# Kernel tuning notes

Measured on AMD Instinct MI355X. Metric: run time of the kernel, lower is better.

The kernel has to match this reference:

```python
"""One layer of a hybrid diffusion / flow-matching backbone over latent tokens, with an un-noised context prefix.

Each layer has two sub-layers that share the residual stream.
  1. A token-mixer sub-layer with parallel head groups (Hymba style). One combined input projection
     feeds two mixers: 12 grouped-query attention heads and 4 Fourier channel groups. Their outputs
     are concatenated and sent through one output projection.
  2. A squared-ReLU MLP.
Both sub-layers use pre-RMSNorm, adaLN shift/scale/gate and plain residual adds. A final RMSNorm is applied.

Inputs:
  x     (BATCH, SEQ, D_MODEL)      noisy latent tokens (flattened grid, GRID_W columns)
  c     (BATCH, D_MODEL)           conditioning vector
  ctx   (BATCH, CTX_LEN, D_MODEL)  context token sequence
  c_ctx (D_MODEL,)                 learned constant conditioning vector for context tokens
  per-layer weights stacked over DEPTH
Output:
  (BATCH, SEQ, D_MODEL) latent stream after the final RMSNorm.
"""
import jax, jax.numpy as jnp
from jax import lax

D_MODEL = 2048
BATCH = 4
SEQ = 2048
DEPTH = 1

GRID_W = 64
CTX_LEN = 256
HEAD_DIM = 128
N_Q_HEADS = 12
N_KV_HEADS = 4
Q_PER_KV = N_Q_HEADS // N_KV_HEADS
N_FOURIER_GROUPS = 4
FOURIER_GROUP_DIM = 128
ATTN_WIDTH = N_Q_HEADS * HEAD_DIM
KV_WIDTH = N_KV_HEADS * HEAD_DIM
FOURIER_WIDTH = N_FOURIER_GROUPS * FOURIER_GROUP_DIM
IN_WIDTH = ATTN_WIDTH + 2 * KV_WIDTH + FOURIER_WIDTH
MIX_WIDTH = ATTN_WIDTH + FOURIER_WIDTH
D_FF = 4 * D_MODEL
Q_BLOCK = 128
ROPE_THETA = 10000.0
ROPE_AXIS_DIM = HEAD_DIM // 2
N_MOD = 6
EPS = 1e-6


def rmsnorm(x, g):
    xf = x.astype(jnp.float32)
    y = xf * lax.rsqrt(jnp.mean(xf * xf, axis=-1, keepdims=True) + EPS)
    return (y * g.astype(jnp.float32)).astype(x.dtype)


def modulate(h, shift, scale):
    return h * (1.0 + scale) + shift


def axial_rope_tables(rows):
    t = jnp.arange(rows * GRID_W)
    row = (t // GRID_W).astype(jnp.float32)
    col = (t % GRID_W).astype(jnp.float32)
    inv = ROPE_THETA ** (-jnp.arange(0, ROPE_AXIS_DIM, 2, dtype=jnp.float32) / ROPE_AXIS_DIM)
    ang_r = row[:, None, None] * inv
    ang_c = col[:, None, None] * inv
    return (jnp.cos(ang_r), jnp.sin(ang_r), jnp.cos(ang_c), jnp.sin(ang_c))


def rotate(x, cos, sin):
    half = x.shape[-1] // 2
    x1, x2 = x[..., :half], x[..., half:]
    return jnp.concatenate([x1 * cos - x2 * sin, x2 * cos + x1 * sin], axis=-1)


def apply_axial_rope(x, tabs):
    cr, sr, cc, sc = tabs
    xf = x.astype(jnp.float32)
    y = jnp.concatenate([rotate(xf[..., :ROPE_AXIS_DIM], cr, sr),
                         rotate(xf[..., ROPE_AXIS_DIM:], cc, sc)], axis=-1)
    return y.astype(x.dtype)


def heads(t, n):
    return t.reshape(t.shape[:-1] + (n, HEAD_DIM))


def gqa_scores_out(qblk, k_f, v_f):
    s = jnp.einsum('bqkgd,bnkd->bkgqn', qblk.astype(jnp.float32), k_f) * (HEAD_DIM ** -0.5)
    p = jax.nn.softmax(s, axis=-1)
    return jnp.einsum('bkgqn,bnkd->bqkgd', p, v_f)


def latent_attention(q, k, v, kc, vc):
    B, S = q.shape[0], q.shape[1]
    nblk = S // Q_BLOCK
    k_f = jnp.concatenate([kc, k], axis=1).astype(jnp.float32)
    v_f = jnp.concatenate([vc, v], axis=1).astype(jnp.float32)
    qb = q.reshape(B, nblk, Q_BLOCK, N_KV_HEADS, Q_PER_KV, HEAD_DIM)
    qb = jnp.moveaxis(qb, 1, 0)
    out = lax.map(lambda qblk: gqa_scores_out(qblk, k_f, v_f), qb)
    out = jnp.moveaxis(out, 0, 1).reshape(B, S, ATTN_WIDTH)
    return out.astype(q.dtype)


def context_attention(qc, kc, vc):
    B, L = qc.shape[0], qc.shape[1]
    qb = qc.reshape(B, L, N_KV_HEADS, Q_PER_KV, HEAD_DIM)
    o = gqa_scores_out(qb, kc.astype(jnp.float32), vc.astype(jnp.float32))
    return o.reshape(B, L, ATTN_WIDTH).astype(qc.dtype)


def fourier_mix(u, w_f):
    B, N = u.shape[0], u.shape[1]
    ug = u.reshape(B, N, N_FOURIER_GROUPS, FOURIER_GROUP_DIM).astype(jnp.float32)
    f = jnp.fft.fft2(ug, axes=(1, 3), norm='ortho').real
    y = jnp.einsum('bngc,gcd->bngd', f, w_f.astype(jnp.float32))
    return y.reshape(B, N, FOURIER_WIDTH).astype(u.dtype)


def split_proj(p):
    q = p[..., :ATTN_WIDTH]
    k = p[..., ATTN_WIDTH:ATTN_WIDTH + KV_WIDTH]
    v = p[..., ATTN_WIDTH + KV_WIDTH:ATTN_WIDTH + 2 * KV_WIDTH]
    u = p[..., ATTN_WIDTH + 2 * KV_WIDTH:]
    return q, k, v, u


def sq_relu_mlp(h, w1, w2):
    a = jax.nn.relu(h @ w1)
    return (a * a) @ w2


def hybrid_layer(x, ctx, mod_lat, mod_ctx, g1, w_in, q_g, k_g, w_f, w_out, g2, w1, w2, tabs, update_ctx):
    sh1, sc1, gt1, sh2, sc2, gt2 = jnp.split(mod_lat, N_MOD, axis=-1)
    csh1, csc1, cgt1, csh2, csc2, cgt2 = jnp.split(mod_ctx, N_MOD, axis=-1)

    hc = modulate(rmsnorm(ctx, g1), csh1, csc1)
    if update_ctx:
        qc, kc, vc, uc = split_proj(hc @ w_in)
    else:
        kv = hc @ w_in[:, ATTN_WIDTH:ATTN_WIDTH + 2 * KV_WIDTH]
        kc, vc = kv[..., :KV_WIDTH], kv[..., KV_WIDTH:]
    kc = rmsnorm(heads(kc, N_KV_HEADS), k_g)
    vc = heads(vc, N_KV_HEADS)

    h = modulate(rmsnorm(x, g1), sh1, sc1)
    q, k, v, u = split_proj(h @ w_in)
    q = apply_axial_rope(rmsnorm(heads(q, N_Q_HEADS), q_g), tabs)
    k = apply_axial_rope(rmsnorm(heads(k, N_KV_HEADS), k_g), tabs)
    v = heads(v, N_KV_HEADS)
    attn = latent_attention(q, k, v, kc, vc)
    four = fourier_mix(u, w_f)
    x = x + gt1 * (jnp.concatenate([attn, four], axis=-1) @ w_out)

    h2 = modulate(rmsnorm(x, g2), sh2, sc2)
    x = x + gt2 * sq_relu_mlp(h2, w1, w2)

    if update_ctx:
        qc = rmsnorm(heads(qc, N_Q_HEADS), q_g)
        attn_c = context_attention(qc, kc, vc)
        four_c = fourier_mix(uc, w_f)
        ctx = ctx + cgt1 * (jnp.concatenate([attn_c, four_c], axis=-1) @ w_out)
        hc2 = modulate(rmsnorm(ctx, g2), csh2, csc2)
        ctx = ctx + cgt2 * sq_relu_mlp(hc2, w1, w2)
    return x, ctx


def setup_inputs(seed: int = 0) -> dict:
    key = jax.random.key(seed)
    ks = jax.random.split(key, 16)
    f32 = jnp.float32
    n = lambda k, shape, s: jax.random.normal(k, shape, f32) * s
    return {
        "x": n(ks[0], (BATCH, SEQ, D_MODEL), 1.0),
        "c": n(ks[1], (BATCH, D_MODEL), 1.0),
        "ctx": n(ks[2], (BATCH, CTX_LEN, D_MODEL), 1.0),
        "c_ctx": n(ks[3], (D_MODEL,), 1.0),
        "w_ada": n(ks[4], (DEPTH, D_MODEL, N_MOD * D_MODEL), D_MODEL ** -0.5),
        "b_ada": n(ks[5], (DEPTH, N_MOD * D_MODEL), 0.02),
        "norm1_g": 1.0 + n(ks[6], (DEPTH, D_MODEL), 0.02),
        "w_in": n(ks[7], (DEPTH, D_MODEL, IN_WIDTH), D_MODEL ** -0.5),
        "q_norm_g": 1.0 + n(ks[8], (DEPTH, HEAD_DIM), 0.02),
        "k_norm_g": 1.0 + n(ks[9], (DEPTH, HEAD_DIM), 0.02),
        "w_fourier": n(ks[10], (DEPTH, N_FOURIER_GROUPS, FOURIER_GROUP_DIM, FOURIER_GROUP_DIM), FOURIER_GROUP_DIM ** -0.5),
        "w_out": n(ks[11], (DEPTH, MIX_WIDTH, D_MODEL), MIX_WIDTH ** -0.5),
        "norm2_g": 1.0 + n(ks[12], (DEPTH, D_MODEL), 0.02),
        "w_mlp1": n(ks[13], (DEPTH, D_MODEL, D_FF), D_MODEL ** -0.5),
        "w_mlp2": n(ks[14], (DEPTH, D_FF, D_MODEL), D_FF ** -0.5),
        "final_norm_g": 1.0 + n(ks[15], (D_MODEL,), 0.02),
    }


def reference(x, c, ctx, c_ctx, w_ada, b_ada, norm1_g, w_in, q_norm_g, k_norm_g, w_fourier,
              w_out, norm2_g, w_mlp1, w_mlp2, final_norm_g):
    ROWS = x.shape[1] // GRID_W
    tabs = axial_rope_tables(ROWS)
    silu_c = jax.nn.silu(c)
    silu_cc = jax.nn.silu(c_ctx)
    for layer in range(DEPTH):
        mod_lat = (silu_c @ w_ada[layer] + b_ada[layer])[:, None, :]
        mod_ctx = (silu_cc @ w_ada[layer] + b_ada[layer])[None, None, :]
        x, ctx = hybrid_layer(x, ctx, mod_lat, mod_ctx, norm1_g[layer], w_in[layer],
                              q_norm_g[layer], k_norm_g[layer], w_fourier[layer], w_out[layer],
                              norm2_g[layer], w_mlp1[layer], w_mlp2[layer], tabs,
                              update_ctx=(layer < DEPTH - 1))
    return rmsnorm(x, final_norm_g)
```

## Files before the change

### kernel.hip

```cpp
#include <hip/hip_runtime.h>
#include <hip/hip_bf16.h>
#include <hip/hip_cooperative_groups.h>
#include <cstdio>
#include <cstdint>
namespace cg = cooperative_groups;

#define LAS __attribute__((address_space(3)))
typedef unsigned short bf16_t;
typedef short bf16x8 __attribute__((ext_vector_type(8)));
typedef short s16x4 __attribute__((ext_vector_type(4)));
typedef float f32x4 __attribute__((ext_vector_type(4)));
typedef float f32x16 __attribute__((ext_vector_type(16)));
typedef unsigned u32x4 __attribute__((ext_vector_type(4)));
typedef unsigned u32x2 __attribute__((ext_vector_type(2)));

constexpr int DM = 2048, NB = 4, SEQ = 2048, CTXL = 256, HD = 128, NQH = 12, NKVH = 4;
constexpr int AW = 1536, KVW = 512, FW = 512, INW = 3072, DFF = 8192, NMOD6 = 6 * DM;
constexpr int MTOK = NB * SEQ, MCTX = NB * CTXL, SKV = SEQ + CTXL;
constexpr float EPS = 1e-6f;

constexpr size_t MiB = 1u << 20;
constexpr size_t WS_MOD = 0;
constexpr size_t WS_GT = 1 * MiB;
constexpr size_t WS_WIN = 2 * MiB;
constexpr size_t WS_WOUT = 14 * MiB;
constexpr size_t WS_W1 = 22 * MiB;
constexpr size_t WS_W2 = 54 * MiB;
constexpr size_t WS_DFT = 86 * MiB;
constexpr size_t WS_H2 = 102 * MiB;
constexpr size_t WS_H = 134 * MiB;
constexpr size_t WS_Q = 170 * MiB;
constexpr size_t WS_K = 194 * MiB;
constexpr size_t WS_V = 203 * MiB;
constexpr size_t WS_U = 212 * MiB;
constexpr size_t WS_ZT = 220 * MiB;
constexpr size_t WS_MIX = 236 * MiB;
constexpr size_t WS_A1 = 134 * MiB;
constexpr size_t WS_END = 268 * MiB;

constexpr int LDS_BYTES = 131072 + 1024;

struct Params { const float* in[16]; float* out; unsigned char* ws; };
enum { I_X = 0, I_C, I_CTX, I_CCTX, I_WADA, I_BADA, I_G1, I_WIN, I_QG, I_KG, I_WF, I_WOUT, I_G2, I_W1, I_W2, I_GF };

__device__ __forceinline__ unsigned cvt_pk_bf16(float lo, float hi) { unsigned r; asm("v_cvt_pk_bf16_f32 %0, %1, %2" : "=v"(r) : "v"(lo), "v"(hi)); return r; }
__device__ __forceinline__ float bf2f(bf16_t v) { return __uint_as_float(((unsigned)v) << 16); }
__device__ __forceinline__ bf16_t f2bf(float f) { return (bf16_t)(cvt_pk_bf16(f, 0.f) & 0xffffu); }
__device__ __forceinline__ float wave_sum(float v) {
#pragma unroll
    for (int o = 1; o < 64; o <<= 1) v += __shfl_xor(v, o);
    return v;
}
#define LDS_WAIT() asm volatile("s_waitcnt lgkmcnt(0)" ::: "memory")

constexpr int BM = 256, BK = 64, HALF = 128, HTB = HALF * BK * 2, NXCD = 8, WGM = 8;
__device__ __forceinline__ int lds_byte(int r, int c) { const int st = (r >> 4) * 2 + (c >> 5), rr = r & 15, cc = c & 31, ob = rr * 64 + cc * 2; return st * 1024 + (ob ^ (((ob >> 9) & 1) << 5)); }
__device__ __forceinline__ void stage_rc(int b, int& R, int& C) { const int st = b / 1024, sb = b % 1024, swz = sb ^ (((sb >> 9) & 1) << 5); R = (st >> 1) * 16 + swz / 64; C = (st & 1) * 32 + (swz % 64) / 2; }
__device__ __forceinline__ int perm32(int rho) { const int n = rho >> 4, i = rho & 15; return 8 * (i >> 2) + 4 * n + (i & 3); }

struct Unit { int pm, pn; const char* a; const char* b; };
enum { G_IN = 0, G_F1, G_F2, G_OUT, G_UP, G_DOWN };

__device__ __forceinline__ void remap_tile(int L, int nM, int nN, int& pm, int& pn) {
    const int nwg = nM * nN; int wgid = L;
    { const int q = nwg / NXCD, r = nwg % NXCD, xcd = wgid % NXCD, off = wgid / NXCD; wgid = (xcd < r ? xcd * (q + 1) : r * (q + 1) + (xcd - r) * q) + off; }
    const int nig = WGM * nN, gid = wgid / nig, fm = gid * WGM, gsz = (nM - fm) < WGM ? (nM - fm) : WGM;
    pm = fm + ((wgid % nig) % gsz); pn = (wgid % nig) / gsz;
}

__device__ __forceinline__ bool get_unit(const unsigned char* ws, int mode, int i, int G, int c, Unit& u) {
    const long L = (long)i * G + c;
    switch (mode) {
    case G_IN: {
        if (L >= 400) return false;
        if (L < 384) remap_tile((int)L, 32, 12, u.pm, u.pn);
        else { const int idx = (int)L - 384; u.pm = 32 + (idx >> 2); u.pn = 6 + (idx & 3); }
        u.a = (const char*)ws + WS_H + (size_t)u.pm * 256 * DM * 2; u.b = (const char*)ws + WS_WIN + (size_t)u.pn * 256 * DM * 2; return true; }
    case G_F1: {
        if (L >= 128) return false;
        const int g = (int)L >> 5; u.pm = g; u.pn = (int)L & 31;
        u.a = (const char*)ws + WS_GT + (size_t)g * 256 * 128 * 2; u.b = (const char*)ws + WS_U + ((size_t)u.pn * 256 * FW + g * 128) * 2; return true; }
    case G_F2: {
        if (L >= 64) return false;
        const int b = (int)L >> 4, pm = ((int)L >> 1) & 7, pn = (int)L & 1; u.pm = b * 8 + pm; u.pn = pn;
        u.a = (const char*)ws + WS_DFT + (size_t)pm * 256 * 4096 * 2; u.b = (const char*)ws + WS_ZT + ((size_t)(b * 512 + pn * 256) * 4096) * 2; return true; }
    case G_OUT: {
        if (L >= 256) return false;
        remap_tile((int)L, 32, 8, u.pm, u.pn);
        u.a = (const char*)ws + WS_MIX + (size_t)u.pm * 256 * DM * 2; u.b = (const char*)ws + WS_WOUT + (size_t)u.pn * 256 * DM * 2; return true; }
    case G_UP: {
        if (L >= 1024) return false;
        remap_tile((int)L, 32, 32, u.pm, u.pn);
        u.a = (const char*)ws + WS_H2 + (size_t)u.pm * 256 * DM * 2; u.b = (const char*)ws + WS_W1 + (size_t)u.pn * 256 * DM * 2; return true; }
    default: {
        if (L >= 256) return false;
        remap_tile((int)L, 32, 8, u.pm, u.pn);
        u.a = (const char*)ws + WS_A1 + (size_t)u.pm * 256 * DFF * 2; u.b = (const char*)ws + WS_W2 + (size_t)u.pn * 256 * DFF * 2; return true; }
    }
}

__device__ __forceinline__ void gemm_epilogue(const Params& P, int mode, const f32x4 (&acc)[2][2][4][2], const Unit& u, int wr, int wc, int fr, int fq) {
    unsigned char* ws = P.ws;
    if (mode == G_OUT || mode == G_DOWN) {
        const float* resid = (mode == G_OUT) ? P.in[I_X] : P.out;
        const float* gate = (const float*)(ws + WS_MOD) + (size_t)(u.pm >> 3) * NMOD6 + (mode == G_OUT ? 2 * DM : 5 * DM);
        const int col0 = u.pn * 256 + wc * 32 + 4 * fq;
        f32x4 gv[2][2];
#pragma unroll
        for (int bj = 0; bj < 2; ++bj)
#pragma unroll
            for (int n = 0; n < 2; ++n) gv[bj][n] = *(const f32x4*)(gate + col0 + bj * HALF + n * 16);
#pragma unroll
        for (int ai = 0; ai < 2; ++ai)
#pragma unroll
            for (int m = 0; m < 4; ++m) {
                const size_t off = (size_t)(u.pm * 256 + ai * HALF + wr * 64 + m * 16 + fr) * DM + col0;
#pragma unroll
                for (int bj = 0; bj < 2; ++bj)
#pragma unroll
                    for (int n = 0; n < 2; ++n) {
                        const f32x4 r = *(const f32x4*)(resid + off + bj * HALF + n * 16);
                        *(f32x4*)(P.out + off + bj * HALF + n * 16) = r + gv[bj][n] * acc[ai][bj][m][n];
                    }
            }
        return;
    }
    bf16_t* base; size_t ld, aistride;
    if (mode == G_IN) {
        const int pm = u.pm, pn = u.pn;
        if (pn < 6) { base = (bf16_t*)(ws + WS_Q) + (size_t)pm * 256 * AW + pn * 256; ld = AW; }
        else if (pn < 10) {
            const size_t krow0 = (pm < 32) ? (size_t)(pm >> 3) * SKV + CTXL + (size_t)(pm & 7) * 256 : (size_t)(pm - 32) * SKV;
            base = (bf16_t*)(ws + (pn < 8 ? WS_K : WS_V)) + krow0 * KVW + ((pn - 6) & 1) * 256; ld = KVW; }
        else { base = (bf16_t*)(ws + WS_U) + (size_t)pm * 256 * FW + (pn - 10) * 256; ld = FW; }
        aistride = 128 * ld;
    } else if (mode == G_F1) {
        const int g = u.pm, b = u.pn >> 3, s0 = (u.pn & 7) * 256;
        base = (bf16_t*)(ws + WS_ZT) + ((size_t)(b * 512 + g * 128) * 4096 + s0); ld = 4096; aistride = 2048;
    } else if (mode == G_F2) {
        base = (bf16_t*)(ws + WS_MIX) + (size_t)u.pm * 256 * DM + AW + u.pn * 256; ld = DM; aistride = 128 * ld;
    } else {
        base = (bf16_t*)(ws + WS_A1) + (size_t)u.pm * 256 * DFF + u.pn * 256; ld = DFF; aistride = 128 * ld;
    }
    const bool relu2 = (mode == G_UP);
    bf16_t* p0 = base + (size_t)(wr * 64 + fr) * ld + wc * 32 + 8 * fq;
#pragma unroll
    for (int ai = 0; ai < 2; ++ai)
#pragma unroll
        for (int m = 0; m < 4; ++m) {
            bf16_t* rowp = p0 + ai * aistride + (size_t)(m * 16) * ld;
#pragma unroll
            for (int bj = 0; bj < 2; ++bj) {
                f32x4 v0 = acc[ai][bj][m][0], v1 = acc[ai][bj][m][1];
                if (relu2) {
#pragma unroll
                    for (int e = 0; e < 4; ++e) { const float a = fmaxf(v0[e], 0.f), b = fmaxf(v1[e], 0.f); v0[e] = a * a; v1[e] = b * b; }
                }
                u32x4 w; w.x = cvt_pk_bf16(v0[0], v0[1]); w.y = cvt_pk_bf16(v0[2], v0[3]); w.z = cvt_pk_bf16(v1[0], v1[1]); w.w = cvt_pk_bf16(v1[2], v1[3]);
                *(u32x4*)(rowp + bj * HALF) = w;
            }
        }
}

__device__ __forceinline__ void gemm_phase(LAS unsigned char* lds, const Params& P, const int mode, const int G, const int c) {
    int tid_ = threadIdx.x; asm volatile("" : "+v"(tid_));
    const int tid = tid_, wid = __builtin_amdgcn_readfirstlane(tid >> 6), lane = tid & 63, wr = wid >> 2, wc = wid & 3, fr = lane & 15, fq = lane >> 4;
    int lda, ldb, K; bool perm = true;
    switch (mode) {
    case G_IN: lda = DM; ldb = DM; K = DM; break;
    case G_F1: lda = 128; ldb = FW; K = 128; break;
    case G_F2: lda = 4096; ldb = 4096; K = 4096; break;
    case G_OUT: lda = DM; ldb = DM; K = DM; perm = false; break;
    case G_UP: lda = DM; ldb = DM; K = DM; break;
    default: lda = DFF; ldb = DFF; K = DFF; perm = false; break;
    }
    const int nt = K / BK;
    unsigned voffA[2], voffB[2];
#pragma unroll
    for (int i = 0; i < 2; ++i) { int R, C; stage_rc(tid * 16 + i * 8192, R, C); const int Rb = perm ? ((R & ~31) + perm32(R & 31)) : R;
        voffA[i] = (unsigned)(R * lda + C) * 2u; voffB[i] = (unsigned)(Rb * ldb + C) * 2u; }
    const size_t kstep = (size_t)(BK * 2);
    const size_t hstepA = (size_t)HALF * lda * 2, hstepB = (size_t)HALF * ldb * 2;
    const unsigned ldsw = (unsigned)wid * 1024u;
    const int aoff = lds_byte(wr * 64 + fr, fq * 8), boff = lds_byte(wc * 32 + fr, fq * 8);
#define PG8_SA(b, h) (((b) * 2 + (h)) * HTB)
#define PG8_SB(b, h) ((4 + (b) * 2 + (h)) * HTB)
#define PG8_STAGE(bufoff, gbase, voff) do { _Pragma("unroll") for (int _i = 0; _i < 2; ++_i) \
        __builtin_amdgcn_global_load_lds((const unsigned*)((const char*)(gbase) + (voff)[_i]), (LAS unsigned*)(lds + (bufoff) + ldsw + _i * 8192), 16, 0, 0); } while (0)
#define PG8_LDA(dst, b, h) do { _Pragma("unroll") for (int m = 0; m < 4; ++m) _Pragma("unroll") for (int k = 0; k < 2; ++k) dst[m][k] = *(const LAS bf16x8*)(lds + PG8_SA(b, h) + aoff + m * 2048 + k * 1024); } while (0)
#define PG8_LDB(dst, b, h) do { _Pragma("unroll") for (int n = 0; n < 2; ++n) _Pragma("unroll") for (int k = 0; k < 2; ++k) dst[n][k] = *(const LAS bf16x8*)(lds + PG8_SB(b, h) + boff + n * 2048 + k * 1024); } while (0)
#define PG8_MMA(ai, bj, At, Bt) do { __builtin_amdgcn_s_setprio(1); _Pragma("unroll") for (int m = 0; m < 4; ++m) _Pragma("unroll") for (int n = 0; n < 2; ++n) _Pragma("unroll") for (int k = 0; k < 2; ++k) \
        acc[ai][bj][m][n] = __builtin_amdgcn_mfma_f32_16x16x32_bf16(Bt[n][k], At[m][k], acc[ai][bj][m][n], 0, 0, 0); __builtin_amdgcn_s_setprio(0); } while (0)
#define PG8_WAIT_V(n) asm volatile("s_waitcnt vmcnt(" #n ")" ::: "memory")
#define PG8_WAIT_L(n) asm volatile("s_waitcnt lgkmcnt(" #n ")" ::: "memory")
#define PG8_BAR __builtin_amdgcn_s_barrier()
#define PG8_SCHED __builtin_amdgcn_sched_barrier(0)
    Unit cur, nxt; int ui = 0;
    if (!get_unit(P.ws, mode, 0, G, c, cur)) return;
    f32x4 acc[2][2][4][2];
#pragma unroll
    for (int a = 0; a < 2; ++a)
#pragma unroll
        for (int b = 0; b < 2; ++b)
#pragma unroll
            for (int m = 0; m < 4; ++m)
#pragma unroll
                for (int n = 0; n < 2; ++n) acc[a][b][m][n] = (f32x4){0.f, 0.f, 0.f, 0.f};
    bf16x8 At[4][2], B0[2][2], B1[2][2];
    const char* cA = cur.a; const char* cB = cur.b;
    PG8_STAGE(PG8_SB(0, 0), cB, voffB); PG8_STAGE(PG8_SB(0, 1), cB + hstepB, voffB); PG8_STAGE(PG8_SA(0, 0), cA, voffA); PG8_STAGE(PG8_SA(0, 1), cA + hstepA, voffA);
    if (wr == 1) PG8_BAR;
    PG8_WAIT_V(2); PG8_BAR;
    PG8_STAGE(PG8_SB(1, 0), cB + kstep, voffB); PG8_STAGE(PG8_SA(1, 0), cA + kstep, voffA); PG8_STAGE(PG8_SB(1, 1), cB + hstepB + kstep, voffB);
    PG8_WAIT_V(6); PG8_BAR;
    for (;;) {
        const bool has_next = get_unit(P.ws, mode, ui + 1, G, c, nxt);
        const char* nA = has_next ? nxt.a : cA; const char* nB = has_next ? nxt.b : cB;
        for (int t = 0; t < nt; t += 2) {
            const bool last = (t == nt - 2);
            const char* a1 = cA + (size_t)(t + 1) * kstep;
            const char* a2 = last ? nA : cA + (size_t)(t + 2) * kstep; const char* b2 = last ? nB : cB + (size_t)(t + 2) * kstep;
            const char* a3 = a2 + kstep; const char* b3 = b2 + kstep;
            PG8_LDB(B0, 0, 0); PG8_LDB(B1, 0, 1); PG8_SCHED; PG8_LDA(At, 0, 0); PG8_STAGE(PG8_SA(1, 1), a1 + hstepA, voffA);
            PG8_WAIT_V(8); PG8_WAIT_L(0); PG8_BAR; PG8_MMA(0, 0, At, B0); PG8_MMA(0, 1, At, B1); PG8_BAR; PG8_SCHED;
            PG8_LDA(At, 0, 1); PG8_STAGE(PG8_SB(0, 0), b2, voffB); PG8_STAGE(PG8_SB(0, 1), b2 + hstepB, voffB); PG8_STAGE(PG8_SA(0, 0), a2, voffA);
            PG8_WAIT_V(8); PG8_WAIT_L(0); PG8_BAR; PG8_MMA(1, 0, At, B0); PG8_MMA(1, 1, At, B1); PG8_BAR; PG8_SCHED;
            PG8_LDB(B0, 1, 0); PG8_LDB(B1, 1, 1); PG8_SCHED; PG8_LDA(At, 1, 0); PG8_STAGE(PG8_SA(0, 1), a2 + hstepA, voffA);
            PG8_WAIT_V(8); PG8_WAIT_L(0); PG8_BAR; PG8_MMA(0, 0, At, B0); PG8_MMA(0, 1, At, B1); PG8_BAR; PG8_SCHED;
            PG8_LDA(At, 1, 1); PG8_STAGE(PG8_SB(1, 0), b3, voffB); PG8_STAGE(PG8_SB(1, 1), b3 + hstepB, voffB); PG8_STAGE(PG8_SA(1, 0), a3, voffA);
            PG8_WAIT_V(8); PG8_WAIT_L(0); PG8_BAR; PG8_MMA(1, 0, At, B0); PG8_MMA(1, 1, At, B1); PG8_BAR; PG8_SCHED;
        }
        if (wr == 0) PG8_BAR;
        gemm_epilogue(P, mode, acc, cur, wr, wc, fr, fq);
        if (!has_next) break;
#pragma unroll
        for (int a = 0; a < 2; ++a)
#pragma unroll
            for (int b = 0; b < 2; ++b)
#pragma unroll
                for (int m = 0; m < 4; ++m)
#pragma unroll
                    for (int n = 0; n < 2; ++n) acc[a][b][m][n] = (f32x4){0.f, 0.f, 0.f, 0.f};
        cur = nxt; cA = nA; cB = nB; ++ui;
        if (wr == 1) PG8_BAR;
    }
    PG8_WAIT_V(0);
    PG8_BAR;
#undef PG8_SA
#undef PG8_SB
#undef PG8_STAGE
#undef PG8_LDA
#undef PG8_LDB
#undef PG8_MMA
#undef PG8_WAIT_V
#undef PG8_WAIT_L
#undef PG8_BAR
#undef PG8_SCHED
}

namespace att {
constexpr int D = 128, NW = 8, QBLK = 32, KVBLK = 64;
constexpr float SCALE = 0.088388347648318440f;
constexpr float THR = 8.f;
constexpr int LDQ = AW, LDK = KVW, LDO = DM;
constexpr size_t SHM_V = KVBLK * D * 2, SHM_K = KVBLK * D * 2, SHM_ATTN = 2 * SHM_V + 2 * SHM_K + NW * 64 * 4;
#define KSWZ(row, colB) ((row) * 256 + ((colB) ^ (((row) & 7) << 4)))
#define SBAR() __builtin_amdgcn_sched_barrier(0)
__device__ __forceinline__ int crow(int r, int hi) { return (r & 3) + 8 * (r >> 2) + 4 * hi; }
__device__ __forceinline__ unsigned cvtpk(float lo, float hi) { unsigned r; asm volatile("v_cvt_pk_bf16_f32 %0, %1, %2" : "=v"(r) : "v"(lo), "v"(hi)); return r; }
__device__ __forceinline__ bf16x8 ld8(const bf16_t* p) { return *reinterpret_cast<const bf16x8*>(p); }

__device__ __forceinline__ void partialSM(f32x16& p0, f32x16& p1, float& m_reg, float& mn, float& alpha) {
  constexpr float C = SCALE * 1.4426950408889634f;
  float pmax = p0[0];
#pragma unroll
  for (int r = 1; r < 16; ++r) pmax = fmaxf(pmax, p0[r]);
#pragma unroll
  for (int r = 0; r < 16; ++r) pmax = fmaxf(pmax, p1[r]);
  { auto rr = __builtin_amdgcn_permlane32_swap(__float_as_uint(pmax), __float_as_uint(pmax), false, false);
    pmax = fmaxf(__uint_as_float(rr[0]), __uint_as_float(rr[1])); }
  if (__builtin_expect(__all(pmax - m_reg <= THR / SCALE), 1)) { mn = m_reg; alpha = 1.f; }
  else { mn = fmaxf(m_reg, pmax); alpha = __builtin_amdgcn_exp2f((m_reg - mn) * C); m_reg = mn; }
  float mnC = -mn * C;
#pragma unroll
  for (int r = 0; r < 16; ++r) p0[r] = fmaf(p0[r], C, mnC);
#pragma unroll
  for (int r = 0; r < 16; ++r) p1[r] = fmaf(p1[r], C, mnC);
#pragma unroll
  for (int r = 0; r < 16; ++r) p0[r] = __builtin_amdgcn_exp2f(p0[r]);
}
__device__ __forceinline__ void finishSM(f32x16& p0, f32x16& p1, float alpha, float& l_reg, bf16x8& pa0, bf16x8& pa1, bf16x8& pa2, bf16x8& pa3) {
#pragma unroll
  for (int r = 0; r < 16; ++r) p1[r] = __builtin_amdgcn_exp2f(p1[r]);
  float ps = 0;
#pragma unroll
  for (int r = 0; r < 16; ++r) ps += p0[r];
#pragma unroll
  for (int r = 0; r < 16; ++r) ps += p1[r];
  { auto rr = __builtin_amdgcn_permlane32_swap(__float_as_uint(ps), __float_as_uint(ps), false, false);
    ps = __uint_as_float(rr[0]) + __uint_as_float(rr[1]); }
  l_reg = l_reg * alpha + ps;
#define PK4(P, BASE, OUT) do { unsigned a0 = cvtpk(P[BASE + 0], P[BASE + 1]), a1 = cvtpk(P[BASE + 2], P[BASE + 3]);   \
    unsigned b0 = cvtpk(P[BASE + 4], P[BASE + 5]), b1 = cvtpk(P[BASE + 6], P[BASE + 7]);                              \
    auto r0 = __builtin_amdgcn_permlane32_swap(a0, b0, false, false); auto r1 = __builtin_amdgcn_permlane32_swap(a1, b1, false, false); \
    u32x4 w = {r0[0], r1[0], r0[1], r1[1]}; OUT = *reinterpret_cast<bf16x8*>(&w); } while (0)
  PK4(p0, 0, pa0); PK4(p0, 8, pa1); PK4(p1, 0, pa2); PK4(p1, 8, pa3);
#undef PK4
}
__device__ __forceinline__ void qkt(f32x16& p0, f32x16& p1, const bf16_t* Ks, const bf16x8* qr, int r32, int hi) {
  p0 = f32x16{}; p1 = f32x16{};
#pragma unroll
  for (int d0 = 0; d0 < 8; ++d0) { int cb = (d0 * 16 + hi * 8) * 2;
    bf16x8 b0 = *reinterpret_cast<const bf16x8*>((const char*)Ks + KSWZ(r32, cb));
    bf16x8 b1 = *reinterpret_cast<const bf16x8*>((const char*)Ks + KSWZ(32 + r32, cb));
    p0 = __builtin_amdgcn_mfma_f32_32x32x16_bf16(b0, qr[d0], p0, 0, 0, 0);
    p1 = __builtin_amdgcn_mfma_f32_32x32x16_bf16(b1, qr[d0], p1, 0, 0, 0); }
}
__device__ __forceinline__ int v_st(int k, int c) { const int kk = (k & ~0xC) | ((k & 4) << 1) | ((k & 8) >> 1); return ((kk >> 3) * 4 + (c >> 5)) * 512 + ((kk & 7) * 32 + (c & 31)) * 2; }
__device__ __forceinline__ int v_rd_base(int lane) { return ((lane & 3) << 3) | (((lane >> 2) & 3) << 6) | (((lane >> 4) & 1) << 5) | (((lane >> 5) & 1) << 8); }
constexpr int v_rd_off(int d0, int ks, int half) { return d0 * 512 + ks * 4096 + half * 2048; }
template <int OFF> __device__ __forceinline__ s16x4 tr_read(int vb) {
  s16x4 r; asm volatile("ds_read_b64_tr_b16 %0, %1 offset:%2" : "=&v"(r) : "v"(vb), "i"(OFF) : "memory"); return r;
}
template <int D0> __device__ __forceinline__ void pv_one(f32x16& od, int vb, bf16x8 pa0, bf16x8 pa1, bf16x8 pa2, bf16x8 pa3) {
  const s16x4 l0 = tr_read<v_rd_off(D0, 0, 0)>(vb), h0 = tr_read<v_rd_off(D0, 0, 1)>(vb), l1 = tr_read<v_rd_off(D0, 1, 0)>(vb), h1 = tr_read<v_rd_off(D0, 1, 1)>(vb);
  const s16x4 l2 = tr_read<v_rd_off(D0, 2, 0)>(vb), h2 = tr_read<v_rd_off(D0, 2, 1)>(vb), l3 = tr_read<v_rd_off(D0, 3, 0)>(vb), h3 = tr_read<v_rd_off(D0, 3, 1)>(vb);
  asm volatile("s_waitcnt lgkmcnt(0)" ::: "memory"); SBAR();
#define PK(L, H) (bf16x8){L[0], L[1], L[2], L[3], H[0], H[1], H[2], H[3]}
  od = __builtin_amdgcn_mfma_f32_32x32x16_bf16(pa0, PK(l0, h0), od, 0, 0, 0);
  od = __builtin_amdgcn_mfma_f32_32x32x16_bf16(pa1, PK(l1, h1), od, 0, 0, 0);
  od = __builtin_amdgcn_mfma_f32_32x32x16_bf16(pa2, PK(l2, h2), od, 0, 0, 0);
  od = __builtin_amdgcn_mfma_f32_32x32x16_bf16(pa3, PK(l3, h3), od, 0, 0, 0);
#undef PK
}
__device__ __forceinline__ void pv_d0(f32x16* o, int vb, bf16x8 pa0, bf16x8 pa1, bf16x8 pa2, bf16x8 pa3) {
  pv_one<0>(o[0], vb, pa0, pa1, pa2, pa3); pv_one<1>(o[1], vb, pa0, pa1, pa2, pa3); pv_one<2>(o[2], vb, pa0, pa1, pa2, pa3); pv_one<3>(o[3], vb, pa0, pa1, pa2, pa3);
}

__device__ __forceinline__ void attn_dense_body(const bf16_t* __restrict__ Qb, const bf16_t* __restrict__ Kh, const bf16_t* __restrict__ Vh,
                                                bf16_t* __restrict__ Ob, int seq, char* lds) {
  int tid_ = threadIdx.x; asm volatile("" : "+v"(tid_));
  const int tid = tid_, wid = tid >> 6, lane = tid & 63, r32 = lane & 31, hi = lane >> 5;
  bf16_t* V_lds = (bf16_t*)lds; bf16_t* K_lds = (bf16_t*)(lds + 2 * SHM_V);
  float* ws = (float*)(lds + 2 * SHM_V + 2 * SHM_K) + wid * 64; float* li_l = ws; float* al_l = ws + 32;
  float m_reg = -1e30f, l_reg = 0; f32x16 o[4] = {}; bf16x8 qr[8];
  const bf16_t* Qw = Qb + (long)(wid * QBLK + r32) * LDQ + hi * 8;
#pragma unroll
  for (int d0 = 0; d0 < 8; ++d0) qr[d0] = ld8(Qw + d0 * 16);
  const int sr = tid >> 4, sc = (tid & 15) * 8, vst0 = v_st(sr, sc), vst1 = v_st(32 + sr, sc);
  const int vb0 = (int)(uintptr_t)V_lds + v_rd_base(lane);
  struct { bf16x8 vs0, vs1, ks0, ks1; } sr_[2];
#define SLOAD(i, k0) do { sr_[i].vs0 = ld8(&Vh[(long)((k0) + sr) * LDK + sc]); sr_[i].vs1 = ld8(&Vh[(long)((k0) + 32 + sr) * LDK + sc]); \
    sr_[i].ks0 = ld8(&Kh[(long)((k0) + sr) * LDK + sc]); sr_[i].ks1 = ld8(&Kh[(long)((k0) + 32 + sr) * LDK + sc]); } while (0)
#define SWRITE(b, i) do { *(bf16x8*)((char*)V_lds + (b) * SHM_V + vst0) = sr_[i].vs0;          \
    *(bf16x8*)((char*)V_lds + (b) * SHM_V + vst1) = sr_[i].vs1; int kc = sc * 2;               \
    *(bf16x8*)((char*)K_lds + (b) * SHM_K + KSWZ(sr, kc)) = sr_[i].ks0;                       \
    *(bf16x8*)((char*)K_lds + (b) * SHM_K + KSWZ(32 + sr, kc)) = sr_[i].ks1; } while (0)
#define SWAIT() asm volatile("s_waitcnt vmcnt(4)" ::: "memory")
#define RESC(a) do { if (__any((a) < 1.f)) { if (hi == 0) al_l[r32] = (a); asm volatile("s_waitcnt lgkmcnt(0)" ::: "memory"); \
    _Pragma("unroll") for (int d = 0; d < 4; ++d) _Pragma("unroll") for (int r = 0; r < 16; ++r) o[d][r] *= al_l[crow(r, hi)]; } } while (0)
  f32x16 pA0, pA1, pB0, pB1; float mnA, mnB, alA, alB; bf16x8 pa0, pa1, pa2, pa3; const int NT = seq / KVBLK;
  constexpr int SE = 0, SO = 1;
  SLOAD(SE, 0); asm volatile("s_waitcnt vmcnt(0)" ::: "memory"); SWRITE(0, SE); __syncthreads();
  qkt(pA0, pA1, K_lds, qr, r32, hi); partialSM(pA0, pA1, m_reg, mnA, alA);
  SLOAD(SO, KVBLK); if (2 < NT) SLOAD(SE, 2 * KVBLK);
  SWAIT(); SWRITE(1, SO); __syncthreads();
  for (int j = 1; j + 1 < NT; j += 2) {
    SBAR(); qkt(pB0, pB1, (bf16_t*)((char*)K_lds + SHM_K), qr, r32, hi);
    finishSM(pA0, pA1, alA, l_reg, pa0, pa1, pa2, pa3); SBAR();
    SLOAD(SO, (j + 2) * KVBLK); SBAR();
    pv_d0(o, vb0, pa0, pa1, pa2, pa3); partialSM(pB0, pB1, m_reg, mnB, alB);
    __syncthreads(); SWAIT(); SWRITE(0, SE);
    RESC(alB); __syncthreads();
    SBAR(); qkt(pA0, pA1, K_lds, qr, r32, hi);
    finishSM(pB0, pB1, alB, l_reg, pa0, pa1, pa2, pa3); SBAR();
    if (j + 3 < NT) SLOAD(SE, (j + 3) * KVBLK); SBAR();
    pv_d0(o, vb0 + (int)SHM_V, pa0, pa1, pa2, pa3); partialSM(pA0, pA1, m_reg, mnA, alA);
    __syncthreads(); SWAIT(); SWRITE(1, SO);
    RESC(alA); __syncthreads();
  }
  SBAR(); qkt(pB0, pB1, (bf16_t*)((char*)K_lds + SHM_K), qr, r32, hi);
  finishSM(pA0, pA1, alA, l_reg, pa0, pa1, pa2, pa3); SBAR();
  pv_d0(o, vb0, pa0, pa1, pa2, pa3); partialSM(pB0, pB1, m_reg, mnB, alB);
  __syncthreads(); RESC(alB);
  finishSM(pB0, pB1, alB, l_reg, pa0, pa1, pa2, pa3); SBAR();
  pv_d0(o, vb0 + (int)SHM_V, pa0, pa1, pa2, pa3);
  if (hi == 0) li_l[r32] = l_reg; asm volatile("s_waitcnt lgkmcnt(0)" ::: "memory");
  float rli[16];
#pragma unroll
  for (int r = 0; r < 16; ++r) rli[r] = __builtin_amdgcn_rcpf(li_l[crow(r, hi)]);
  bf16_t* Ow = Ob + (long)(wid * QBLK) * LDO;
#pragma unroll
  for (int r = 0; r < 16; ++r) { int orow = crow(r, hi);
#pragma unroll
    for (int d0 = 0; d0 < 4; ++d0) Ow[(long)orow * LDO + d0 * 32 + r32] = f2bf(o[d0][r] * rli[r]); }
  __syncthreads();
#undef SLOAD
#undef SWRITE
#undef SWAIT
#undef RESC
}
#undef KSWZ
#undef SBAR
}

__device__ __forceinline__ void transpose_item(const float* __restrict__ W, int K, int N, bf16_t* __restrict__ WT, LAS float* scr, int item, int lane) {
    const int nblk = N / 32, kb = item / nblk, nb = item % nblk, k0 = 64 * kb, n0 = 32 * nb;
#pragma unroll 8
    for (int i = 0; i < 32; ++i) { const int kk = 2 * i + (lane >> 5); scr[kk * 33 + (lane & 31)] = W[(size_t)(k0 + kk) * N + n0 + (lane & 31)]; }
    LDS_WAIT();
    const int c = lane & 7;
#pragma unroll
    for (int j = 0; j < 4; ++j) { const int n = (lane >> 3) + 8 * j; const LAS float* s = scr + (8 * c) * 33 + n;
        u32x4 o; o.x = cvt_pk_bf16(s[0 * 33], s[1 * 33]); o.y = cvt_pk_bf16(s[2 * 33], s[3 * 33]); o.z = cvt_pk_bf16(s[4 * 33], s[5 * 33]); o.w = cvt_pk_bf16(s[6 * 33], s[7 * 33]);
        *(u32x4*)(WT + (size_t)(n0 + n) * K + k0 + 8 * c) = o; }
    LDS_WAIT();
}

__device__ __forceinline__ void phase0(const Params& P, LAS unsigned char* lds, int G) {
    int tid_ = threadIdx.x; asm volatile("" : "+v"(tid_));
    const int tid = tid_, wid = tid >> 6, lane = tid & 63;
    unsigned char* ws = P.ws;
    {
        LAS float* sl = (LAS float*)lds;
        for (int i = tid; i < 5 * DM; i += 512) { const float v = (i < 4 * DM) ? P.in[I_C][i] : P.in[I_CCTX][i - 4 * DM]; sl[i] = v / (1.f + expf(-v)); }
        __syncthreads();
        LAS float* red = (LAS float*)(lds + 40960);
        float* mod = (float*)(ws + WS_MOD);
        const float* w_ada = P.in[I_WADA];
        for (int it = blockIdx.x; it < 768; it += G) {
            const int cc = it % 48, kc = it / 48;
            const int kb = kc * 128 + wid * 16;
            const float* wp = w_ada + (size_t)kb * NMOD6 + cc * 256 + lane * 4;
            f32x4 acc[5];
#pragma unroll
            for (int r = 0; r < 5; ++r) acc[r] = (f32x4){0.f, 0.f, 0.f, 0.f};
#pragma unroll
            for (int i = 0; i < 16; ++i) {
                const f32x4 wv = *(const f32x4*)(wp + (size_t)i * NMOD6);
#pragma unroll
                for (int r = 0; r < 5; ++r) { const float s = sl[r * DM + kb + i]; acc[r] += wv * s; }
            }
#pragma unroll
            for (int r = 0; r < 5; ++r) *(LAS f32x4*)(red + (wid * 5 + r) * 256 + lane * 4) = acc[r];
            __syncthreads();
            if (tid < 320) {
                const int r = tid >> 6, q = tid & 63;
                f32x4 s = (f32x4){0.f, 0.f, 0.f, 0.f};
#pragma unroll
                for (int w = 0; w < 8; ++w) s += *(const LAS f32x4*)(red + (w * 5 + r) * 256 + q * 4);
                if (kc == 0) s += *(const f32x4*)(P.in[I_BADA] + cc * 256 + q * 4);
                float* dst = mod + (size_t)r * NMOD6 + cc * 256 + q * 4;
                unsafeAtomicAdd(dst + 0, s[0]); unsafeAtomicAdd(dst + 1, s[1]); unsafeAtomicAdd(dst + 2, s[2]); unsafeAtomicAdd(dst + 3, s[3]);
            }
            __syncthreads();
        }
    }
    {
        LAS float* scr = (LAS float*)(lds + wid * 8448);
        const int gw = blockIdx.x * 8 + wid, NGW = G * 8;
        constexpr int I_A = (DM / 64) * (INW / 32), I_B = (DM / 64) * (DM / 32), I_C1 = (DM / 64) * (DFF / 32), I_D = (DFF / 64) * (DM / 32);
        for (int it = gw; it < I_A + I_B + I_C1 + I_D; it += NGW) {
            int r = it;
            if (r < I_A) { transpose_item(P.in[I_WIN], DM, INW, (bf16_t*)(ws + WS_WIN), scr, r, lane); continue; } r -= I_A;
            if (r < I_B) { transpose_item(P.in[I_WOUT], DM, DM, (bf16_t*)(ws + WS_WOUT), scr, r, lane); continue; } r -= I_B;
            if (r < I_C1) { transpose_item(P.in[I_W1], DM, DFF, (bf16_t*)(ws + WS_W1), scr, r, lane); continue; } r -= I_C1;
            transpose_item(P.in[I_W2], DFF, DM, (bf16_t*)(ws + WS_W2), scr, r, lane);
        }
        __syncthreads();
    }
    {
        LAS float* ct = (LAS float*)lds;
        for (int j = tid; j < 2048; j += 512) ct[j] = cospif((float)j * (1.0f / 1024.0f));
        __syncthreads();
        bf16_t* dft = (bf16_t*)(ws + WS_DFT);
        for (int idx = blockIdx.x * 512 + tid; idx < 2048 * 512; idx += G * 512) {
            const int k = idx >> 9, n0 = (idx & 511) * 8, part = n0 >> 11, nn = n0 & 2047;
            float v[8];
#pragma unroll
            for (int e = 0; e < 8; ++e) { const int j = (k * (nn + e)) & 2047; v[e] = ct[part ? ((j - 512) & 2047) : j]; }
            u32x4 o; o.x = cvt_pk_bf16(v[0], v[1]); o.y = cvt_pk_bf16(v[2], v[3]); o.z = cvt_pk_bf16(v[4], v[5]); o.w = cvt_pk_bf16(v[6], v[7]);
            *(u32x4*)(dft + (size_t)k * 4096 + n0) = o;
        }
        bf16_t* gt = (bf16_t*)(ws + WS_GT);
        const float* wf = P.in[I_WF];
        for (int idx = blockIdx.x * 512 + tid; idx < 4 * 2 * 128 * 128; idx += G * 512) {
            const int d = idx & 127, cch = (idx >> 7) & 127, part = (idx >> 14) & 1, g = idx >> 15;
            float sum = 0.f;
            for (int l = 0; l < 128; ++l) {
                const int j = (cch * l) & 127;
                const float cs = part ? -ct[((j - 32) & 127) * 16] : ct[j * 16];
                sum += cs * wf[(size_t)(g * 128 + l) * 128 + d];
            }
            gt[(size_t)((g * 2 + part) * 128 + d) * 128 + cch] = f2bf(sum * (1.0f / 512.0f));
        }
    }
}

template <int MODE> __device__ __forceinline__ void rows_pass(const Params& P, int G) {
    int tid_ = threadIdx.x; asm volatile("" : "+v"(tid_));
    const int tid = tid_, wid = tid >> 6, lane = tid & 63;
    const int gw = blockIdx.x * 8 + wid, NGW = G * 8;
    const int nrows = (MODE == 0) ? (MTOK + MCTX) : MTOK;
    const float* mod = (const float*)(P.ws + WS_MOD);
    const float* gain = P.in[MODE == 0 ? I_G1 : (MODE == 1 ? I_G2 : I_GF)];
    for (int r = gw; r < nrows; r += NGW) {
        const float* src; int mr;
        if (MODE == 0) { if (r < MTOK) { src = P.in[I_X] + (size_t)r * DM; mr = r >> 11; } else { src = P.in[I_CTX] + (size_t)(r - MTOK) * DM; mr = 4; } }
        else { src = P.out + (size_t)r * DM; mr = r >> 11; }
        f32x4 v[8]; float ss = 0.f;
#pragma unroll
        for (int j = 0; j < 8; ++j) { v[j] = *(const f32x4*)(src + (lane + 64 * j) * 4); ss += (v[j].x * v[j].x + v[j].y * v[j].y) + (v[j].z * v[j].z + v[j].w * v[j].w); }
        const float rstd = rsqrtf(wave_sum(ss) * (1.0f / DM) + EPS);
#pragma unroll
        for (int j = 0; j < 8; ++j) {
            const int col = (lane + 64 * j) * 4;
            const f32x4 g = *(const f32x4*)(gain + col);
            f32x4 y = v[j] * rstd * g;
            if (MODE == 2) { *(f32x4*)(P.out + (size_t)r * DM + col) = y; }
            else {
                const float* mrow = mod + (size_t)mr * NMOD6 + (MODE == 0 ? 0 : 3 * DM);
                const f32x4 sh = *(const f32x4*)(mrow + col), sc = *(const f32x4*)(mrow + DM + col);
                y = y * (1.0f + sc) + sh;
                u32x2 o; o.x = cvt_pk_bf16(y.x, y.y); o.y = cvt_pk_bf16(y.z, y.w);
                bf16_t* dst = (bf16_t*)(P.ws + (MODE == 0 ? WS_H : WS_H2)) + (size_t)r * DM + col;
                *(u32x2*)dst = o;
            }
        }
    }
}

__device__ __forceinline__ void qk_norm_rope(const Params& P, int G) {
    int tid_ = threadIdx.x; asm volatile("" : "+v"(tid_));
    const int tid = tid_, wid = tid >> 6, lane = tid & 63, sub = lane >> 5, i = lane & 31;
    const int gw = blockIdx.x * 8 + wid, NGW = G * 8;
    const float inv = powf(10000.0f, -(float)(2 * i) / 64.0f);
    constexpr int NQ = MTOK * NQH, NK = NB * SKV * NKVH;
    for (int it = gw; it < (NQ + NK) / 2; it += NGW) {
        const int hr = it * 2 + sub;
        bf16_t* p; const float* g; int pos; bool rope;
        if (hr < NQ) { const int row = hr / NQH, h = hr - row * NQH; p = (bf16_t*)(P.ws + WS_Q) + (size_t)row * AW + h * HD; g = P.in[I_QG]; pos = row & (SEQ - 1); rope = true; }
        else { const int r2 = hr - NQ, kr = r2 >> 2, h = r2 & 3; p = (bf16_t*)(P.ws + WS_K) + (size_t)kr * KVW + h * HD; g = P.in[I_KG]; const int t = kr % SKV; rope = t >= CTXL; pos = t - CTXL; }
        float x0 = bf2f(p[i]), x1 = bf2f(p[i + 32]), x2 = bf2f(p[64 + i]), x3 = bf2f(p[96 + i]);
        float ss = (x0 * x0 + x1 * x1) + (x2 * x2 + x3 * x3);
#pragma unroll
        for (int o = 1; o < 32; o <<= 1) ss += __shfl_xor(ss, o);
        const float rstd = rsqrtf(ss * (1.0f / HD) + EPS);
        x0 *= rstd * g[i]; x1 *= rstd * g[i + 32]; x2 *= rstd * g[64 + i]; x3 *= rstd * g[96 + i];
        if (rope) {
            const float ar = (float)(pos >> 6) * inv, ac = (float)(pos & 63) * inv;
            const float cr = cosf(ar), sr = sinf(ar), cc = cosf(ac), sc = sinf(ac);
            const float y0 = x0 * cr - x1 * sr, y1 = x1 * cr + x0 * sr, y2 = x2 * cc - x3 * sc, y3 = x3 * cc + x2 * sc;
            x0 = y0; x1 = y1; x2 = y2; x3 = y3;
        }
        p[i] = f2bf(x0); p[i + 32] = f2bf(x1); p[64 + i] = f2bf(x2); p[96 + i] = f2bf(x3);
    }
}

__device__ __forceinline__ void attention_phase(const Params& P, unsigned char* lds, int G) {
    const int c = blockIdx.x;
    for (int j = 0;; ++j) {
        int au;
        if (G == 256) { if (c < 64) { if (j > 0) break; au = c; } else { au = 64 + (c - 64) + 192 * j; } }
        else au = c + G * j;
        if (au >= NB * NQH * 8) break;
        const int qb = au & 7, bh = au >> 3, h = bh % NQH, b = bh / NQH;
        const bf16_t* Qb = (const bf16_t*)(P.ws + WS_Q) + (size_t)(b * SEQ + qb * 256) * AW + h * HD;
        const bf16_t* Kh = (const bf16_t*)(P.ws + WS_K) + (size_t)b * SKV * KVW + (h / 3) * HD;
        const bf16_t* Vh = (const bf16_t*)(P.ws + WS_V) + (size_t)b * SKV * KVW + (h / 3) * HD;
        bf16_t* Ob = (bf16_t*)(P.ws + WS_MIX) + (size_t)(b * SEQ + qb * 256) * DM + h * HD;
        att::attn_dense_body(Qb, Kh, Vh, Ob, SKV, (char*)lds);
    }
}

__global__ void __launch_bounds__(512, 2) fwd_megakernel(Params P) {
    extern __shared__ __attribute__((aligned(16))) unsigned char lds[];
    cg::grid_group grid = cg::this_grid();
    const int G = gridDim.x, c = blockIdx.x;
    LAS unsigned char* l3 = (LAS unsigned char*)lds;
#pragma nounroll
    for (int ph = 0; ph < 10; ++ph) {
        int gm = -1;
        switch (ph) {
        case 0: phase0(P, l3, G); break;
        case 1: rows_pass<0>(P, G); break;
        case 2: gm = G_IN; break;
        case 3: qk_norm_rope(P, G); gm = G_F1; break;
        case 4: gm = G_F2; break;
        case 5: gm = G_OUT; break;
        case 6: rows_pass<1>(P, G); break;
        case 7: gm = G_UP; break;
        case 8: gm = G_DOWN; break;
        default: rows_pass<2>(P, G); break;
        }
#ifndef NO_GEMM
        if (gm >= 0) gemm_phase(l3, P, gm, G, c);
#endif
#ifndef NO_ATT
        if (ph == 4) attention_phase(P, lds, G);
#endif
        if (ph < 9) grid.sync();
    }
}

extern "C" void kernel_launch(void* const* d_in, const int* in_sizes, int n_in, void* d_out, int out_size, void* d_ws, size_t ws_size, hipStream_t stream) {
    static int grid_blocks = 0;
    if (grid_blocks == 0) {
        if (n_in != 16 || out_size != MTOK * DM || ws_size < WS_END) { fprintf(stderr, "kernel_launch: unexpected shapes (n_in %d out %d ws %zu)\n", n_in, out_size, ws_size); grid_blocks = -1; return; }
        int dev = 0, cus = 0, per_cu = 0;
        hipGetDevice(&dev);
        hipDeviceGetAttribute(&cus, hipDeviceAttributeMultiprocessorCount, dev);
        if (hipFuncSetAttribute((const void*)fwd_megakernel, hipFuncAttributeMaxDynamicSharedMemorySize, LDS_BYTES) != hipSuccess) { fprintf(stderr, "kernel_launch: hipFuncSetAttribute failed\n"); grid_blocks = -1; return; }
        if (hipOccupancyMaxActiveBlocksPerMultiprocessor(&per_cu, (const void*)fwd_megakernel, 512, LDS_BYTES) != hipSuccess || per_cu < 1) { fprintf(stderr, "kernel_launch: occupancy query failed (%d)\n", per_cu); per_cu = 1; }
        (void)hipGetLastError();
        grid_blocks = cus;
    }
    if (grid_blocks < 0) return;
    hipMemsetAsync((char*)d_ws + WS_MOD, 0, 5 * NMOD6 * sizeof(float), stream);
    Params p{};
    for (int i = 0; i < 16; ++i) p.in[i] = (const float*)d_in[i];
    p.out = (float*)d_out; p.ws = (unsigned char*)d_ws;
    void* args[] = {&p};
    hipError_t e = hipLaunchCooperativeKernel((const void*)fwd_megakernel, dim3(grid_blocks), dim3(512), args, LDS_BYTES, stream);
    if (e != hipSuccess) fprintf(stderr, "cooperative launch failed: %s (grid %d)\n", hipGetErrorString(e), grid_blocks);
}
#ifdef TEST_KERNELS
__global__ void __launch_bounds__(512, 2) t_att(Params P) { extern __shared__ __attribute__((aligned(16))) unsigned char lds[]; attention_phase(P, lds, gridDim.x); }
__global__ void __launch_bounds__(512, 2) t_gemm(Params P, int mode) { extern __shared__ __attribute__((aligned(16))) unsigned char lds[]; gemm_phase((LAS unsigned char*)lds, P, mode, gridDim.x, blockIdx.x); }
__global__ void __launch_bounds__(512, 2) t_gemm_up(Params P) { extern __shared__ __attribute__((aligned(16))) unsigned char lds[]; gemm_phase((LAS unsigned char*)lds, P, G_UP, gridDim.x, blockIdx.x); }
__global__ void __launch_bounds__(512, 2) t_gemm_out(Params P) { extern __shared__ __attribute__((aligned(16))) unsigned char lds[]; gemm_phase((LAS unsigned char*)lds, P, G_OUT, gridDim.x, blockIdx.x); }
#endif
```

Measured before the change: 1.280 ms.

## Replace cooperative grid.sync with hierarchical per-XCD atomic barrier

Adds a two-level grid barrier that counts arrivals per XCD (read from a hardware register), elects one block per XCD to synchronize at a top-level counter, then releases its local peers. All phase barriers after phase 0 use it in place of cg grid.sync, aiming to cut cross-die atomic traffic and barrier latency. It includes spin timeouts, a widened memset to clear the control words, and probe-only code paths behind a PROBE macro. It risks memory-ordering bugs or deadlock if blocks on an XCD are counted incorrectly.

```diff
diff --git a/kernel.hip b/kernel.hip
--- a/kernel.hip
+++ b/kernel.hip
@@ -5,6 +5,9 @@
 #include <cstdint>
 namespace cg = cooperative_groups;
 
+#ifndef PROBE
+#define PROBE 0
+#endif
 #define LAS __attribute__((address_space(3)))
 typedef unsigned short bf16_t;
 typedef short bf16x8 __attribute__((ext_vector_type(8)));
@@ -21,6 +24,8 @@
 
 constexpr size_t MiB = 1u << 20;
 constexpr size_t WS_MOD = 0;
+constexpr size_t WS_BAR = 245760;
+constexpr size_t WS_CTL_BYTES = 262144;
 constexpr size_t WS_GT = 1 * MiB;
 constexpr size_t WS_WIN = 2 * MiB;
 constexpr size_t WS_WOUT = 14 * MiB;
@@ -417,11 +422,11 @@
     LDS_WAIT();
 }
 
-__device__ __forceinline__ void phase0(const Params& P, LAS unsigned char* lds, int G) {
+__device__ __forceinline__ void phase0(const Params& P, LAS unsigned char* lds, int G, bool do_ada) {
     int tid_ = threadIdx.x; asm volatile("" : "+v"(tid_));
     const int tid = tid_, wid = tid >> 6, lane = tid & 63;
     unsigned char* ws = P.ws;
-    {
+    if (do_ada) {
         LAS float* sl = (LAS float*)lds;
         for (int i = tid; i < 5 * DM; i += 512) { const float v = (i < 4 * DM) ? P.in[I_C][i] : P.in[I_CCTX][i - 4 * DM]; sl[i] = v / (1.f + expf(-v)); }
         __syncthreads();
@@ -573,16 +578,86 @@
     }
 }
 
+
+#define XB_TMO      128
+#define XB_XCNT(j)  (256  + 64 * (j))
+#define XB_XSUB(j)  (1280 + 64 * (j))
+#define XB_XGEN(j)  (2304 + 64 * (j))
+#define XB_TOP      3328
+#define XB_TOPGEN   3392
+#define XCD_BAR_WORDS 3456
+#define XB_SPIN_CAP (1u << 22)
+__device__ __forceinline__ unsigned xb_ld(unsigned* p)              { return __hip_atomic_load(p, __ATOMIC_RELAXED, __HIP_MEMORY_SCOPE_AGENT); }
+__device__ __forceinline__ unsigned xb_add(unsigned* p, unsigned v) { return __hip_atomic_fetch_add(p, v, __ATOMIC_RELAXED, __HIP_MEMORY_SCOPE_AGENT); }
+__device__ __forceinline__ unsigned xb_xcc_id() { return (unsigned)__builtin_amdgcn_s_getreg((3 << 11) | 20) & 0xFu; }
+#define XB_SPIN(cond, bar) do { unsigned _sp = 0; while (cond) { __builtin_amdgcn_s_sleep(1); \
+    if ((++_sp & 255u) == 0u) { if (xb_ld(&(bar)[XB_TMO])) break; if (_sp > XB_SPIN_CAP) { atomicAdd(&(bar)[XB_TMO], 1u); break; } } } } while (0)
+struct XcdBarrier { unsigned* bar; unsigned x; volatile LAS unsigned* st; };
+__device__ __forceinline__ XcdBarrier xcd_barrier_post(unsigned* bar, volatile LAS unsigned* st) {
+    XcdBarrier b; b.bar = bar; b.x = xb_xcc_id(); b.st = st;
+    if (threadIdx.x == 0) (void)xb_add(&bar[XB_XCNT(b.x)], 1u);
+    return b;
+}
+__device__ __forceinline__ void xcd_barrier_complete(unsigned* bar, unsigned x, unsigned& nloc, unsigned& nx) {
+    const unsigned G = gridDim.x * gridDim.y * gridDim.z;
+    unsigned sum, cnt, mine, sp = 0u;
+    for (;;) {
+        sum = 0u; cnt = 0u; mine = 0u;
+#pragma unroll
+        for (unsigned j = 0; j < 16; ++j) { const unsigned c = xb_ld(&bar[XB_XCNT(j)]); sum += c; cnt += (c > 0u) ? 1u : 0u; mine = (j == x) ? c : mine; }
+        if (sum == G) break;
+        __builtin_amdgcn_s_sleep(1);
+        if ((++sp & 255u) == 0u) { if (xb_ld(&bar[XB_TMO])) break; if (sp > XB_SPIN_CAP) { atomicAdd(&bar[XB_TMO], 1u); break; } }
+    }
+    nloc = mine > 0u ? mine : 1u; nx = cnt > 0u ? cnt : 1u;
+}
+__device__ __forceinline__ void xcd_barrier(const XcdBarrier& b) {
+    asm volatile("s_waitcnt vmcnt(0)" ::: "memory");
+    __syncthreads();
+    if (threadIdx.x == 0) {
+        unsigned* bar = b.bar;
+        __builtin_amdgcn_s_waitcnt(0);
+        unsigned nloc = b.st[0], nx = b.st[1];
+        if (nloc == 0u) { xcd_barrier_complete(bar, b.x, nloc, nx); b.st[0] = nloc; b.st[1] = nx; }
+        const unsigned old = xb_add(&bar[XB_XSUB(b.x)], 1u);
+        const unsigned gen = old / nloc;
+        if (old + 1u == (gen + 1u) * nloc) {
+            __builtin_amdgcn_fence(__ATOMIC_RELEASE, "agent");
+            asm volatile("s_waitcnt vmcnt(0)" ::: "memory");
+            const unsigned og = xb_add(&bar[XB_TOP], 1u);
+            const unsigned tg = og / nx;
+            if (og + 1u == (tg + 1u) * nx) xb_add(&bar[XB_TOPGEN], 1u);
+            else XB_SPIN(xb_ld(&bar[XB_TOPGEN]) == tg, bar);
+            __builtin_amdgcn_fence(__ATOMIC_ACQUIRE, "agent");
+            xb_add(&bar[XB_XGEN(b.x)], 1u);
+            asm volatile("s_waitcnt vmcnt(0)" ::: "memory");
+        } else {
+            XB_SPIN(xb_ld(&bar[XB_XGEN(b.x)]) == gen, bar);
+            __builtin_amdgcn_fence(__ATOMIC_ACQUIRE, "agent");
+            asm volatile("s_waitcnt vmcnt(0)" ::: "memory");
+        }
+    }
+    __syncthreads();
+}
+
 __global__ void __launch_bounds__(512, 2) fwd_megakernel(Params P) {
     extern __shared__ __attribute__((aligned(16))) unsigned char lds[];
     cg::grid_group grid = cg::this_grid();
     const int G = gridDim.x, c = blockIdx.x;
     LAS unsigned char* l3 = (LAS unsigned char*)lds;
+    volatile LAS unsigned* misc = (volatile LAS unsigned*)(l3 + 131072);
+    if (threadIdx.x < 64) misc[threadIdx.x] = 0u;
+    __syncthreads();
+    XcdBarrier xbar = xcd_barrier_post((unsigned*)(P.ws + WS_BAR), misc + 8);
 #pragma nounroll
     for (int ph = 0; ph < 10; ++ph) {
         int gm = -1;
         switch (ph) {
-        case 0: phase0(P, l3, G); break;
+#if PROBE == 2
+        case 0: phase0(P, l3, G, true); __syncthreads(); phase0(P, l3, G, false); break;
+#else
+        case 0: phase0(P, l3, G, true); break;
+#endif
         case 1: rows_pass<0>(P, G); break;
         case 2: gm = G_IN; break;
         case 3: qk_norm_rope(P, G); gm = G_F1; break;
@@ -599,7 +674,17 @@
 #ifndef NO_ATT
         if (ph == 4) attention_phase(P, lds, G);
 #endif
-        if (ph < 9) grid.sync();
+#if PROBE == 3
+        if (ph == 7) { __syncthreads(); gemm_phase(l3, P, gm, G, c); }
+#endif
+#if PROBE == 4
+        if (ph == 4) { __syncthreads(); gemm_phase(l3, P, gm, G, c); attention_phase(P, lds, G); }
+#endif
+#if PROBE == 1
+        if (ph < 9) xcd_barrier(xbar);
+#endif
+        if (ph == 0) grid.sync();
+        else if (ph < 9) xcd_barrier(xbar);
     }
 }
 
@@ -608,15 +693,15 @@
     if (grid_blocks == 0) {
         if (n_in != 16 || out_size != MTOK * DM || ws_size < WS_END) { fprintf(stderr, "kernel_launch: unexpected shapes (n_in %d out %d ws %zu)\n", n_in, out_size, ws_size); grid_blocks = -1; return; }
         int dev = 0, cus = 0, per_cu = 0;
-        hipGetDevice(&dev);
-        hipDeviceGetAttribute(&cus, hipDeviceAttributeMultiprocessorCount, dev);
+        (void)hipGetDevice(&dev);
+        (void)hipDeviceGetAttribute(&cus, hipDeviceAttributeMultiprocessorCount, dev);
         if (hipFuncSetAttribute((const void*)fwd_megakernel, hipFuncAttributeMaxDynamicSharedMemorySize, LDS_BYTES) != hipSuccess) { fprintf(stderr, "kernel_launch: hipFuncSetAttribute failed\n"); grid_blocks = -1; return; }
         if (hipOccupancyMaxActiveBlocksPerMultiprocessor(&per_cu, (const void*)fwd_megakernel, 512, LDS_BYTES) != hipSuccess || per_cu < 1) { fprintf(stderr, "kernel_launch: occupancy query failed (%d)\n", per_cu); per_cu = 1; }
         (void)hipGetLastError();
         grid_blocks = cus;
     }
     if (grid_blocks < 0) return;
-    hipMemsetAsync((char*)d_ws + WS_MOD, 0, 5 * NMOD6 * sizeof(float), stream);
+    (void)hipMemsetAsync((char*)d_ws + WS_MOD, 0, WS_CTL_BYTES, stream);
     Params p{};
     for (int i = 0; i < 16; ++i) p.in[i] = (const float*)d_in[i];
     p.out = (float*)d_out; p.ws = (unsigned char*)d_ws;
```

After: 1.104 ms. -13.8%, faster.
